# Performance work log

Hardware: AMD Instinct MI355X
Metric: run time of the kernel (lower is better)

Reference implementation:

```python
"""Hybrid diffusion / flow-matching backbone: DEPTH layers with parallel head groups.

Each layer: adaLN-modulated pre-RMSNorm -> ONE combined input projection whose columns
are split among three parallel token mixers (differential attention with QK-norm and
2-D axial rotary, multi-scale centred pooling, Conformer convolution module) -> outputs
concatenated over head groups -> ONE output projection -> gated residual; then an
adaLN-modulated pre-RMSNorm SwiGLU FFN with gated residual.
Context tokens are an un-noised prefix passing through the same layer weights,
modulated by c_ctx; they read only context tokens, latent tokens read context + latent.

Inputs:  x (BATCH, SEQ, D_MODEL), c (BATCH, D_MODEL), ctx (BATCH, CTX_LEN, D_MODEL),
         c_ctx (D_MODEL,), per-layer parameters stacked on a leading DEPTH axis.
Output:  latent stream (BATCH, SEQ, D_MODEL).
"""
import math
import jax, jax.numpy as jnp
from jax import lax

D_MODEL = 1024
BATCH = 2
SEQ = 8192
DEPTH = 4

GRID_W = 64
CTX_LEN = 256

ATTN_HEADS = 4
ATTN_HEAD_DIM = 64
ATTN_V_DIM = 2 * ATTN_HEAD_DIM
ATTN_WIDTH = ATTN_HEADS * ATTN_V_DIM
QK_WIDTH = ATTN_HEADS * 2 * ATTN_HEAD_DIM
POOL_WINDOWS = (2, 4, 8, 16)
POOL_WIDTH = D_MODEL // 4
POOL_GROUP = POOL_WIDTH // len(POOL_WINDOWS)
CONV_WIDTH = D_MODEL // 4
CONV_KERNEL = 31
CONV_PAD = CONV_KERNEL // 2

MIX_WIDTH = ATTN_WIDTH + POOL_WIDTH + CONV_WIDTH
IN_WIDTH = 2 * QK_WIDTH + ATTN_WIDTH + POOL_WIDTH + 2 * CONV_WIDTH
SPLITS = (QK_WIDTH, 2 * QK_WIDTH, 2 * QK_WIDTH + ATTN_WIDTH,
          2 * QK_WIDTH + ATTN_WIDTH + POOL_WIDTH,
          2 * QK_WIDTH + ATTN_WIDTH + POOL_WIDTH + CONV_WIDTH)

FFN_HIDDEN = ((8 * D_MODEL + 3 * 256 - 1) // (3 * 256)) * 256
ROPE_THETA = 10000.0
EPS = 1e-6
BLOCK_Q = 128


def rms_norm(x, g):
    xf = x.astype(jnp.float32)
    y = xf * lax.rsqrt(jnp.mean(xf * xf, axis=-1, keepdims=True) + EPS)
    return (y * g.astype(jnp.float32)).astype(x.dtype)


def layer_norm(x, g, b):
    xf = x.astype(jnp.float32)
    mu = jnp.mean(xf, axis=-1, keepdims=True)
    var = jnp.mean(jnp.square(xf - mu), axis=-1, keepdims=True)
    y = (xf - mu) * lax.rsqrt(var + EPS)
    return (y * g.astype(jnp.float32) + b.astype(jnp.float32)).astype(x.dtype)


def adaln(cond, w_mod, b_mod):
    m = jnp.dot(jax.nn.silu(cond), w_mod) + b_mod
    return jnp.split(m[..., None, :], 6, axis=-1)


def modulate(h, shift, scale):
    return h * (1.0 + scale) + shift


def axial_rope_tables(n_rows):
    row = jnp.repeat(jnp.arange(n_rows), GRID_W).astype(jnp.float32)
    col = jnp.tile(jnp.arange(GRID_W), n_rows).astype(jnp.float32)
    half = ATTN_HEAD_DIM // 2
    inv_freq = ROPE_THETA ** (-jnp.arange(0, half, 2, dtype=jnp.float32) / half)
    ang = jnp.concatenate([row[:, None] * inv_freq, col[:, None] * inv_freq], axis=-1)
    return jnp.cos(ang), jnp.sin(ang)


def apply_rope(x, cos, sin):
    x1 = x[..., 0::2].astype(jnp.float32)
    x2 = x[..., 1::2].astype(jnp.float32)
    y1 = x1 * cos - x2 * sin
    y2 = x1 * sin + x2 * cos
    return jnp.stack([y1, y2], axis=-1).reshape(x.shape).astype(x.dtype)


def project_inputs(h, w_in, q_g, k_g):
    B, L, _ = h.shape
    proj = jnp.einsum('bld,de->ble', h, w_in)
    q, k, v, u_pool, a_conv, b_conv = jnp.split(proj, list(SPLITS), axis=-1)
    q = rms_norm(q.reshape(B, L, ATTN_HEADS, 2, ATTN_HEAD_DIM), q_g).transpose(0, 2, 3, 1, 4)
    k = rms_norm(k.reshape(B, L, ATTN_HEADS, 2, ATTN_HEAD_DIM), k_g).transpose(0, 2, 3, 1, 4)
    v = v.reshape(B, L, ATTN_HEADS, ATTN_V_DIM).transpose(0, 2, 1, 3)
    return q, k, v, u_pool, a_conv, b_conv


def diff_attention(q, k_all, v_all, lam):
    B, H, _, Lq, dh = q.shape
    nb = Lq // BLOCK_Q
    qb = q.reshape(B, H, 2, nb, BLOCK_Q, dh).transpose(3, 0, 1, 2, 4, 5)
    scale = dh ** -0.5

    def one_block(q_blk):
        s = jnp.einsum('bhcqd,bhckd->bhcqk', q_blk, k_all).astype(jnp.float32) * scale
        p = jax.nn.softmax(s, axis=-1)
        a = p[:, :, 0] - lam * p[:, :, 1]
        return jnp.einsum('bhqk,bhkd->bhqd', a.astype(v_all.dtype), v_all)

    o = lax.map(one_block, qb)
    return o.transpose(1, 2, 0, 3, 4).reshape(B, H, Lq, v_all.shape[-1])


def diff_attn_post(o, subln_g, lambda_init):
    B, H, L, dv = o.shape
    o = rms_norm(o, subln_g) * (1.0 - lambda_init)
    return o.transpose(0, 2, 1, 3).reshape(B, L, H * dv)


def multiscale_pool(u):
    B, L, C = u.shape
    uf = u.astype(jnp.float32)
    csum = jnp.concatenate([jnp.zeros((B, 1, C), jnp.float32), jnp.cumsum(uf, axis=1)], axis=1)
    t = jnp.arange(L)
    outs = []
    for gi, w in enumerate(POOL_WINDOWS):
        lo = jnp.clip(t - w // 2, 0, L)
        hi = jnp.clip(t + w - w // 2, 0, L)
        sl = slice(gi * POOL_GROUP, (gi + 1) * POOL_GROUP)
        seg = csum[:, :, sl]
        cnt = (hi - lo).astype(jnp.float32)[None, :, None]
        outs.append((seg[:, hi] - seg[:, lo]) / cnt - uf[:, :, sl])
    return jnp.concatenate(outs, axis=-1).astype(u.dtype)


def pool_mixer(u, pool_w, pool_scale):
    B, L, _ = u.shape
    p = multiscale_pool(u).reshape(B, L, len(POOL_WINDOWS), POOL_GROUP)
    y = jnp.einsum('blgc,gce->blge', p, pool_w).reshape(B, L, POOL_WIDTH)
    return y * pool_scale


def conformer_conv(a, b, dw_w, dw_b, ln_g, ln_b):
    u = a * jax.nn.sigmoid(b)
    y = lax.conv_general_dilated(
        u, dw_w[:, None, :].astype(u.dtype), window_strides=(1,),
        padding=((CONV_PAD, CONV_PAD),), dimension_numbers=('NWC', 'WIO', 'NWC'),
        feature_group_count=CONV_WIDTH)
    y = layer_norm(y + dw_b, ln_g, ln_b)
    return jax.nn.silu(y)


def swiglu(h, w_in, w_out):
    gu = jnp.einsum('bld,de->ble', h, w_in)
    g, u = jnp.split(gu, 2, axis=-1)
    return jnp.einsum('blf,fd->bld', jax.nn.silu(g) * u, w_out)


def setup_inputs(seed: int = 0) -> dict:
    key = jax.random.key(seed)
    ks = jax.random.split(key, 26)
    f32 = jnp.float32
    n = lambda k, s: jax.random.normal(k, s, f32)
    return {
        "x": n(ks[0], (BATCH, SEQ, D_MODEL)),
        "c": n(ks[1], (BATCH, D_MODEL)),
        "ctx": n(ks[2], (BATCH, CTX_LEN, D_MODEL)),
        "c_ctx": n(ks[3], (D_MODEL,)),
        "w_mod": n(ks[4], (DEPTH, D_MODEL, 6 * D_MODEL)) * (0.5 * D_MODEL ** -0.5),
        "b_mod": n(ks[5], (DEPTH, 6 * D_MODEL)) * 0.01,
        "norm1_g": 1.0 + 0.02 * n(ks[6], (DEPTH, D_MODEL)),
        "w_in": n(ks[7], (DEPTH, D_MODEL, IN_WIDTH)) * D_MODEL ** -0.5,
        "q_norm_g": 1.0 + 0.02 * n(ks[8], (DEPTH, ATTN_HEAD_DIM)),
        "k_norm_g": 1.0 + 0.02 * n(ks[9], (DEPTH, ATTN_HEAD_DIM)),
        "lambda_q1": 0.1 * n(ks[10], (DEPTH, ATTN_HEAD_DIM)),
        "lambda_k1": 0.1 * n(ks[11], (DEPTH, ATTN_HEAD_DIM)),
        "lambda_q2": 0.1 * n(ks[12], (DEPTH, ATTN_HEAD_DIM)),
        "lambda_k2": 0.1 * n(ks[13], (DEPTH, ATTN_HEAD_DIM)),
        "subln_g": 1.0 + 0.02 * n(ks[14], (DEPTH, ATTN_V_DIM)),
        "pool_w": n(ks[15], (DEPTH, len(POOL_WINDOWS), POOL_GROUP, POOL_GROUP)) * POOL_GROUP ** -0.5,
        "pool_scale": 1.0 + 0.02 * n(ks[16], (DEPTH, POOL_WIDTH)),
        "conv_dw_w": n(ks[17], (DEPTH, CONV_KERNEL, CONV_WIDTH)) * CONV_KERNEL ** -0.5,
        "conv_dw_b": 0.01 * n(ks[18], (DEPTH, CONV_WIDTH)),
        "conv_ln_g": 1.0 + 0.02 * n(ks[19], (DEPTH, CONV_WIDTH)),
        "conv_ln_b": 0.01 * n(ks[20], (DEPTH, CONV_WIDTH)),
        "w_out": n(ks[21], (DEPTH, MIX_WIDTH, D_MODEL)) * MIX_WIDTH ** -0.5,
        "norm2_g": 1.0 + 0.02 * n(ks[22], (DEPTH, D_MODEL)),
        "w_ffn_in": n(ks[23], (DEPTH, D_MODEL, 2 * FFN_HIDDEN)) * D_MODEL ** -0.5,
        "w_ffn_out": n(ks[24], (DEPTH, FFN_HIDDEN, D_MODEL)) * FFN_HIDDEN ** -0.5,
    }


def reference(x, c, ctx, c_ctx, w_mod, b_mod, norm1_g, w_in, q_norm_g, k_norm_g,
              lambda_q1, lambda_k1, lambda_q2, lambda_k2, subln_g, pool_w, pool_scale,
              conv_dw_w, conv_dw_b, conv_ln_g, conv_ln_b, w_out, norm2_g, w_ffn_in,
              w_ffn_out):
    B, L, _ = x.shape
    rows = L // GRID_W
    cos, sin = axial_rope_tables(rows)
    xc = ctx
    for l in range(DEPTH):
        last = l == DEPTH - 1
        lambda_init = 0.8 - 0.6 * math.exp(-0.3 * l)
        lam = (jnp.exp(jnp.sum(lambda_q1[l] * lambda_k1[l]).astype(jnp.float32))
               - jnp.exp(jnp.sum(lambda_q2[l] * lambda_k2[l]).astype(jnp.float32))
               + lambda_init)
        sh1, sc1, g1, sh2, sc2, g2 = adaln(c, w_mod[l], b_mod[l])
        csh1, csc1, cg1, csh2, csc2, cg2 = adaln(c_ctx, w_mod[l], b_mod[l])

        h = modulate(rms_norm(x, norm1_g[l]), sh1, sc1)
        hc = modulate(rms_norm(xc, norm1_g[l]), csh1, csc1)
        q, k, v, up, ca, cb = project_inputs(h, w_in[l], q_norm_g[l], k_norm_g[l])
        qc, kc, vc, upc, cac, cbc = project_inputs(hc, w_in[l], q_norm_g[l], k_norm_g[l])
        q = apply_rope(q, cos, sin)
        k = apply_rope(k, cos, sin)
        k_all = jnp.concatenate([kc, k], axis=3)
        v_all = jnp.concatenate([vc, v], axis=2)
        attn = diff_attn_post(diff_attention(q, k_all, v_all, lam), subln_g[l], lambda_init)
        pool_o = pool_mixer(up, pool_w[l], pool_scale[l])
        conv_o = conformer_conv(ca, cb, conv_dw_w[l], conv_dw_b[l], conv_ln_g[l], conv_ln_b[l])
        mix = jnp.concatenate([attn, pool_o, conv_o], axis=-1)
        x = x + g1 * jnp.einsum('blm,md->bld', mix, w_out[l])

        x = x + g2 * swiglu(modulate(rms_norm(x, norm2_g[l]), sh2, sc2), w_ffn_in[l], w_ffn_out[l])

        if not last:
            attn_c = diff_attn_post(diff_attention(qc, kc, vc, lam), subln_g[l], lambda_init)
            pool_c = pool_mixer(upc, pool_w[l], pool_scale[l])
            conv_c = conformer_conv(cac, cbc, conv_dw_w[l], conv_dw_b[l], conv_ln_g[l], conv_ln_b[l])
            mix_c = jnp.concatenate([attn_c, pool_c, conv_c], axis=-1)
            xc = xc + cg1 * jnp.einsum('blm,md->bld', mix_c, w_out[l])
            xc = xc + cg2 * swiglu(modulate(rms_norm(xc, norm2_g[l]), csh2, csc2),
                                   w_ffn_in[l], w_ffn_out[l])
    return x
```

## Files before the change

### kernel.hip

```cpp
#include <hip/hip_runtime.h>
#include <hip/hip_cooperative_groups.h>
#include <cstdio>
#include <cstdint>
namespace cg = cooperative_groups;
namespace pg8 {
#define PG8_LAS __attribute__((address_space(3)))
typedef unsigned short bf16_t;
typedef short bf16x8 __attribute__((ext_vector_type(8)));
typedef float f32x4 __attribute__((ext_vector_type(4)));
typedef unsigned u32x4 __attribute__((ext_vector_type(4)));
constexpr int BM = 256, BK = 64, HALF = 128, HTB = HALF * BK * 2  , STAGE_BYTES = 8 * HTB, NXCD = 8, WGM = 8;

__host__ __device__ __forceinline__ int lds_byte(int r, int c) { const int st = (r >> 4) * 2 + (c >> 5), rr = r & 15, cc = c & 31, ob = rr * 64 + cc * 2; return st * 1024 + (ob ^ (((ob >> 9) & 1) << 5)); }
__host__ __device__ __forceinline__ void stage_rc(int b, int& R, int& C) { const int st = b / 1024, sb = b % 1024, swz = sb ^ (((sb >> 9) & 1) << 5); R = (st >> 1) * 16 + swz / 64; C = (st & 1) * 32 + (swz % 64) / 2; }
__host__ __device__ __forceinline__ int perm32(int rho) { const int n = rho >> 4, i = rho & 15; return 8 * (i >> 2) + 4 * n + (i & 3); }

struct Unit { int pm, pn; };
struct Gemm { const bf16_t* A; const bf16_t* Bt; int M, N, K; };

struct StaticOrder {
    int nM, nN, nwg, G, c;
    __host__ __device__ void init(int M, int N, int G_, int c_) { nM = M / BM; nN = N / BM; nwg = nM * nN; G = G_; c = c_; }
    __host__ __device__ bool next(int i, Unit& u) const {
        const long L = (long)i * G + c; if (L >= nwg) return false;
// ... 461 lines not shown
    const int r = lane & 31, h = lane >> 5;
    const int qg = wid & 3, c = wid >> 2;
    const int NT = qbase < CTXL ? (CTXL / 64) : NTK;
    const int qidx = qbase + qg * 32 + r;
    const size_t bh = (size_t)(b * 4 + head);
    const bf16_t* Qc = Qb + (bh * 2 + c) * (LK * 64);
    const unsigned char* K0 = (const unsigned char*)(Kb + (bh * 2) * (LK * 64));
    const unsigned char* V0 = (const unsigned char*)(Vb + bh * (LK * 128));
    const unsigned goff = (unsigned)(wid * 1024 + lane * 16);
    const unsigned ldsb = (unsigned)(size_t)lds;
    constexpr int VRING = 65536;
#define AT_DMA_K(t, slot) do { const unsigned _d = (unsigned)__builtin_amdgcn_readfirstlane((int)(ldsb + (unsigned)((slot) * 16384 + wid * 1024))); \
        glds16s(goff, K0 + (size_t)(t) * 8192, _d); glds16s(goff, K0 + (size_t)(LK * 128) + (size_t)(t) * 8192, _d + 8192u); } while (0)
#define AT_DMA_V(t, slot) do { const unsigned _d = (unsigned)__builtin_amdgcn_readfirstlane((int)(ldsb + (unsigned)(VRING + (slot) * 16384 + wid * 1024))); \
        glds16s(goff, V0 + (size_t)(t) * 16384, _d); glds16s(goff, V0 + (size_t)(t) * 16384 + 8192, _d + 8192u); } while (0)
    AT_DMA_K(0, 0); AT_DMA_V(0, 0); AT_DMA_K(1, 1);
    bf16x8 q[4];
#pragma unroll
    for (int d0 = 0; d0 < 4; ++d0) q[d0] = *(const bf16x8*)(Qc + (size_t)(qidx >> 6) * 4096 + (size_t)(2 * d0 + h) * 512 + (size_t)(qidx & 63) * 8);
    AT_DMA_K(2, 2);
    f32x16 O[4];
#pragma unroll
    for (int d = 0; d < 4; ++d)
#pragma unroll
        for (int i = 0; i < 16; ++i) O[d][i] = 0.f;
    float lsum = 0.f;
    const int koff = c * 8192 + h * 1024 + r * 16;
    const int g1 = (lane >> 4) & 1, qq = (lane & 15) >> 2, pp = lane & 3;
    const int vlo = VRING + 64 * (4 * h + qq) + 16 * (2 * g1 + ((pp >> 1) ^ h)) + 8 * (pp & 1);
    const int vhi = VRING + 2048 + 64 * (4 * h + qq) + 16 * (2 * (g1 ^ 1) + ((pp >> 1) ^ h)) + 8 * (pp & 1);
    bf16x8 kf[8];
#define AT_KLOAD2(j, slot) do { kf[2 * (j)] = *(const LAS bf16x8*)(lds + (slot) * 16384 + koff + (j) * 2048); kf[2 * (j) + 1] = *(const LAS bf16x8*)(lds + (slot) * 16384 + koff + (j) * 2048 + 512); } while (0)
#define AT_VFRAG(dst, vp, n) do { const s16x4 lo_ = tr16((vp) + vlo + ((n) >> 2) * 4096 + ((n) & 3) * 512), hi_ = tr16((vp) + vhi + ((n) >> 2) * 4096 + ((n) & 3) * 512); \
        dst = (bf16x8){lo_[0], lo_[1], lo_[2], lo_[3], hi_[0], hi_[1], hi_[2], hi_[3]}; } while (0)
    f32x16 pA0, pA1, pB0, pB1;
    u32x4 pw0, pw1, pw2, pw3;
    const f32x16 zero16 = {0.f, 0.f, 0.f, 0.f, 0.f, 0.f, 0.f, 0.f, 0.f, 0.f, 0.f, 0.f, 0.f, 0.f, 0.f, 0.f};
    int sl_prev = 0, sl_cur = 0, sl_next = 1;
#define AT_ROT() do { sl_prev = sl_cur; sl_cur = sl_next; sl_next = (sl_next == 2) ? 0 : sl_next + 1; } while (0)
    AT_WAIT_BAR(6);
    AT_KLOAD2(0, 0); AT_KLOAD2(1, 0); AT_KLOAD2(2, 0); AT_KLOAD2(3, 0);
    pA0 = __builtin_amdgcn_mfma_f32_32x32x16_bf16(kf[0], q[0], zero16, 0, 0, 0); pA1 = __builtin_amdgcn_mfma_f32_32x32x16_bf16(kf[1], q[0], zero16, 0, 0, 0);
#pragma unroll
    for (int d0 = 1; d0 < 4; ++d0) { pA0 = __builtin_amdgcn_mfma_f32_32x32x16_bf16(kf[2 * d0], q[d0], pA0, 0, 0, 0); pA1 = __builtin_amdgcn_mfma_f32_32x32x16_bf16(kf[2 * d0 + 1], q[d0], pA1, 0, 0, 0); }
#pragma unroll
    for (int i = 0; i < 16; ++i) { pA0[i] = __builtin_amdgcn_exp2f(pA0[i]); pA1[i] = __builtin_amdgcn_exp2f(pA1[i]); }
    AT_WAIT_BAR(0);
    AT_DMA_K(3, 3); AT_DMA_V(1, 1);
    AT_ROT();
    AT_KLOAD2(0, 1); AT_KLOAD2(1, 1);
    AT_WAIT_BAR(4);
#define AT_PK(P, B) pkbf(P[B], P[B + 1])
#define AT_GAPA(MF, P, B, PW, X, Y) do { MF; sacc = fadd_s(sacc, P[B]); sacc = fadd_s(sacc, P[B + 1]); sacc = fadd_s(sacc, P[B + 2]); sacc = fadd_s(sacc, P[B + 3]); PW.X = AT_PK(P, B); PW.Y = AT_PK(P, B + 2); AT_SB(); } while (0)
#define AT_GAPB(n, C, B) do { if ((n) + 2 < 16) AT_VFRAG(vfr[((n) + 2) % 3], vp_, (n) + 2); \
        O[(n) & 3] = __builtin_amdgcn_mfma_f32_32x32x16_bf16(vfr[(n) % 3], __builtin_bit_cast(bf16x8, pwv[(n) >> 2]), O[(n) & 3], 0, 0, 0); \
        C[B] = __builtin_amdgcn_exp2f(C[B]); C[B + 1] = __builtin_amdgcn_exp2f(C[B + 1]); AT_SB(); } while (0)
#define AT_STEP(C0, C1, P0, P1, t, GK, GV, GL) do { AT_SB(); \
        const LAS unsigned char* vp_ = lds + sl_prev * 16384; float sacc = 0.f; \
        AT_KLOAD2(2, (t) & 3); AT_KLOAD2(3, (t) & 3); AT_SB(); \
        AT_GAPA(C0 = __builtin_amdgcn_mfma_f32_32x32x16_bf16(kf[0], q[0], zero16, 0, 0, 0), P0, 0, pw0, x, y); \
        AT_GAPA(C1 = __builtin_amdgcn_mfma_f32_32x32x16_bf16(kf[1], q[0], zero16, 0, 0, 0), P0, 4, pw0, z, w); \
        AT_GAPA(C0 = __builtin_amdgcn_mfma_f32_32x32x16_bf16(kf[2], q[1], C0, 0, 0, 0), P0, 8, pw1, x, y); \
        AT_GAPA(C1 = __builtin_amdgcn_mfma_f32_32x32x16_bf16(kf[3], q[1], C1, 0, 0, 0), P0, 12, pw1, z, w); \
        AT_GAPA(C0 = __builtin_amdgcn_mfma_f32_32x32x16_bf16(kf[4], q[2], C0, 0, 0, 0), P1, 0, pw2, x, y); \
        AT_GAPA(C1 = __builtin_amdgcn_mfma_f32_32x32x16_bf16(kf[5], q[2], C1, 0, 0, 0), P1, 4, pw2, z, w); \
        bf16x8 vfr[3]; AT_VFRAG(vfr[0], vp_, 0); AT_VFRAG(vfr[1], vp_, 1); AT_SB(); \
        AT_GAPA(C0 = __builtin_amdgcn_mfma_f32_32x32x16_bf16(kf[6], q[3], C0, 0, 0, 0), P1, 8, pw3, x, y); \
        AT_GAPA(C1 = __builtin_amdgcn_mfma_f32_32x32x16_bf16(kf[7], q[3], C1, 0, 0, 0), P1, 12, pw3, z, w); \
        lsum += sacc; \
        if (GK) AT_DMA_K((t) + 3, ((t) + 3) & 3); if (GV) AT_DMA_V((t) + 1, sl_next); \
        const u32x4 pwv[4] = {pw0, pw1, pw2, pw3}; AT_SB(); \
        AT_GAPB(0, C0, 0); AT_GAPB(1, C0, 2); AT_GAPB(2, C0, 4); AT_GAPB(3, C0, 6); \
        if (GL) { AT_KLOAD2(0, ((t) + 1) & 3); AT_SB(); } AT_GAPB(4, C0, 8); \
        if (GL) { AT_KLOAD2(1, ((t) + 1) & 3); AT_SB(); } AT_GAPB(5, C0, 10); \
        AT_GAPB(6, C0, 12); AT_GAPB(7, C0, 14); \
        AT_GAPB(8, C1, 0); AT_GAPB(9, C1, 2); AT_GAPB(10, C1, 4); AT_GAPB(11, C1, 6); AT_GAPB(12, C1, 8); AT_GAPB(13, C1, 10); AT_GAPB(14, C1, 12); AT_GAPB(15, C1, 14); \
    } while (0)
#define AT_ENDW(tt) do { if ((tt) + 3 < NT) { AT_WAIT_BAR(4); } else if ((tt) + 2 < NT) { AT_WAIT_BAR(2); } else { AT_WAIT_BAR(0); } } while (0)
    int t = 1;
    for (; t + 5 < NT; t += 2) {
        AT_STEP(pB0, pB1, pA0, pA1, t, true, true, true);     AT_WAIT_BAR(4); AT_ROT();
        AT_STEP(pA0, pA1, pB0, pB1, t + 1, true, true, true); AT_WAIT_BAR(4); AT_ROT();
    }
    for (; t + 1 < NT; t += 2) {
        AT_STEP(pB0, pB1, pA0, pA1, t, (t + 3 < NT), (t + 1 < NT), (t + 1 < NT));         AT_ENDW(t);     AT_ROT();
        AT_STEP(pA0, pA1, pB0, pB1, t + 1, (t + 4 < NT), (t + 2 < NT), (t + 2 < NT));     AT_ENDW(t + 1); AT_ROT();
    }
    AT_STEP(pB0, pB1, pA0, pA1, NT - 1, false, false, false);
    {
        float sacc = 0.f;
#pragma unroll
        for (int i = 0; i < 16; ++i) sacc += pB0[i] + pB1[i];
        lsum += sacc;
        pw0 = (u32x4){AT_PK(pB0, 0), AT_PK(pB0, 2), AT_PK(pB0, 4), AT_PK(pB0, 6)}; pw1 = (u32x4){AT_PK(pB0, 8), AT_PK(pB0, 10), AT_PK(pB0, 12), AT_PK(pB0, 14)};
        pw2 = (u32x4){AT_PK(pB1, 0), AT_PK(pB1, 2), AT_PK(pB1, 4), AT_PK(pB1, 6)}; pw3 = (u32x4){AT_PK(pB1, 8), AT_PK(pB1, 10), AT_PK(pB1, 12), AT_PK(pB1, 14)};
        const u32x4 pwv[4] = {pw0, pw1, pw2, pw3};
        const LAS unsigned char* vp_ = lds + sl_cur * 16384;
#pragma unroll
        for (int n = 0; n < 16; ++n) { bf16x8 vf_; AT_VFRAG(vf_, vp_, n); O[n & 3] = __builtin_amdgcn_mfma_f32_32x32x16_bf16(vf_, __builtin_bit_cast(bf16x8, pwv[n >> 2]), O[n & 3], 0, 0, 0); }
    }
#undef AT_STEP
#undef AT_GAPA
#undef AT_GAPB
#undef AT_ENDW
#undef AT_PK
#undef AT_ROT
#undef AT_KLOAD2
#undef AT_VFRAG
#undef AT_DMA_K
#undef AT_DMA_V
    asm volatile("s_waitcnt vmcnt(0) lgkmcnt(0)" ::: "memory");
    __builtin_amdgcn_s_barrier();
    asm volatile("" ::: "memory");
    const float lt = lsum + __shfl_xor(lsum, 32);
    int tid_e = threadIdx.x; asm volatile("" : "+v"(tid_e));
    const int lane_e = tid_e & 63, h_e = lane_e >> 5, qidx_e = qbase + qg * 32 + (lane_e & 31);
    LAS float* X = (LAS float*)lds + qg * 4096 + lane_e;
    if (c == 1) {
        const float sc = lam / lt;
#pragma unroll
        for (int d = 0; d < 4; ++d)
#pragma unroll
            for (int i = 0; i < 16; ++i) X[(d * 16 + i) * 64] = O[d][i] * sc;
    }
    asm volatile("s_waitcnt lgkmcnt(0)" ::: "memory");
    __builtin_amdgcn_s_barrier();
    asm volatile("" ::: "memory");
    if (c == 0) {
        const float i0 = 1.f / lt;
        float ss = 0.f;
#pragma unroll
        for (int d = 0; d < 4; ++d)
#pragma unroll
            for (int i = 0; i < 16; ++i) { const float o = O[d][i] * i0 - X[(d * 16 + i) * 64]; O[d][i] = o; ss += o * o; }
        ss += __shfl_xor(ss, 32);
        const float rn = rsqrtf(ss * (1.f / 128.f) + EPSN) * post_scale;
        const int qrow = qbase < CTXL ? (MLAT + b * CTXL + qidx_e) : (b * SEQ + qidx_e - CTXL);
        bf16_t* orow = mix + (size_t)qrow * DM + head * 128;
#pragma unroll
        for (int d = 0; d < 4; ++d)
#pragma unroll
            for (int i4 = 0; i4 < 4; ++i4) {
                const int dv = 32 * d + 8 * i4 + 4 * h_e;
                const f32x4 g = *(const f32x4*)(subg + dv);
                u32x2 w; w.x = pkbf(O[d][4 * i4] * rn * g[0], O[d][4 * i4 + 1] * rn * g[1]); w.y = pkbf(O[d][4 * i4 + 2] * rn * g[2], O[d][4 * i4 + 3] * rn * g[3]);
                *(u32x2*)(orow + dv) = w;
            }
    }
    asm volatile("s_waitcnt vmcnt(0) lgkmcnt(0)" ::: "memory");
    __builtin_amdgcn_s_barrier();
    asm volatile("" ::: "memory");
}

template <int W> __device__ __forceinline__ void pool_win(const float* up, int seq0, int L, int tfirst, int ch, LAS float* Pout) {
    constexpr int LO = W / 2, HI = W - W / 2, NV = 31 + W;
    float u[NV];
#pragma unroll
    for (int j = 0; j < NV; ++j) { const int tt = tfirst - LO + j; u[j] = (tt >= 0 && tt < L) ? up[(size_t)(seq0 + tt) * 256 + ch] : 0.f; }
    float c[NV + 1]; c[0] = 0.f;
#pragma unroll
    for (int j = 0; j < NV; ++j) c[j + 1] = c[j] + u[j];
#pragma unroll
    for (int i = 0; i < 32; ++i) {
        const int t = tfirst + i; int lo = t - LO, hi = t + HI; lo = lo < 0 ? 0 : lo; hi = hi > L ? L : hi;
        Pout[i * 256] = (c[i + W] - c[i]) / (float)(hi - lo) - u[i + LO];
    }
}
__device__ __forceinline__ void pool_unit(LAS unsigned char* lds, const float* upool, const float* pw  , const float* pscale, bf16_t* mix, int row0) {
    int tid_l = threadIdx.x; asm volatile("" : "+v"(tid_l)); const int tid = tid_l, lane = tid & 63, wid = __builtin_amdgcn_readfirstlane(tid >> 6);
    LAS float* P = (LAS float*)lds;
    int seq0, L;
    if (row0 < MLAT) { seq0 = row0 & ~(SEQ - 1); L = SEQ; } else { seq0 = MLAT + ((row0 - MLAT) & ~(CTXL - 1)); L = CTXL; }
    {
        const int g = wid & 3, half = wid >> 2, ch = g * 64 + lane, tfirst = row0 - seq0 + half * 32;
        LAS float* Pout = P + (half * 32) * 256 + ch;
        if (g == 0) pool_win<2>(upool, seq0, L, tfirst, ch, Pout);
        else if (g == 1) pool_win<4>(upool, seq0, L, tfirst, ch, Pout);
        else if (g == 2) pool_win<8>(upool, seq0, L, tfirst, ch, Pout);
        else pool_win<16>(upool, seq0, L, tfirst, ch, Pout);
    }
    __syncthreads();
    {
        const int g = wid & 3, half = wid >> 2;
        float wv[64];
#pragma unroll
        for (int c = 0; c < 64; ++c) wv[c] = pw[(size_t)(g * 64 + c) * 64 + lane];
        const float sc = pscale[g * 64 + lane];
#pragma unroll 2
        for (int i = 0; i < 32; ++i) {
            const int tk = half * 32 + i;
            const LAS f32x4* pr = (const LAS f32x4*)(P + tk * 256 + g * 64);
            float a0 = 0.f, a1 = 0.f, a2 = 0.f, a3 = 0.f;
#pragma unroll
            for (int c4 = 0; c4 < 16; ++c4) { const f32x4 p4 = pr[c4]; a0 += p4[0] * wv[4 * c4]; a1 += p4[1] * wv[4 * c4 + 1]; a2 += p4[2] * wv[4 * c4 + 2]; a3 += p4[3] * wv[4 * c4 + 3]; }
            const float y = ((a0 + a1) + (a2 + a3)) * sc;
            const unsigned bits = pkbf(y, 0.f);
            mix[(size_t)(row0 + tk) * DM + 512 + g * 64 + lane] = (bf16_t)(bits & 0xffffu);
        }
    }
    __syncthreads();
}

__device__ __forceinline__ void conv_unit(LAS unsigned char* lds, const float* uconv, const float* cw  , const float* cb, const float* lng, const float* lnb, bf16_t* mix, int row0) {
    int tid_l = threadIdx.x; asm volatile("" : "+v"(tid_l)); const int tid = tid_l, lane = tid & 63, wid = tid >> 6;
    LAS float* Y = (LAS float*)lds;
    int seq0, L;
    if (row0 < MLAT) { seq0 = row0 & ~(SEQ - 1); L = SEQ; } else { seq0 = MLAT + ((row0 - MLAT) & ~(CTXL - 1)); L = CTXL; }
    {
        const int ch = tid & 255, half = tid >> 8;
        float w[31];
#pragma unroll
        for (int j = 0; j < 31; ++j) w[j] = cw[j * 256 + ch];
        const float bias = cb[ch];
        for (int i8 = 0; i8 < 4; ++i8) {
            const int t0 = row0 - seq0 + half * 32 + i8 * 8;
            float uwin[38];
#pragma unroll
            for (int j = 0; j < 38; ++j) { const int tt = t0 - 15 + j; uwin[j] = (tt >= 0 && tt < L) ? uconv[(size_t)(seq0 + tt) * 256 + ch] : 0.f; }
#pragma unroll
            for (int i = 0; i < 8; ++i) {
                float a = bias;
#pragma unroll
                for (int j = 0; j < 31; ++j) a += uwin[i + j] * w[j];
                Y[(half * 32 + i8 * 8 + i) * 256 + ch] = a;
            }
        }
    }
    __syncthreads();
    {
        const f32x4 g4 = *(const f32x4*)(lng + 4 * lane), b4 = *(const f32x4*)(lnb + 4 * lane);
        for (int i = 0; i < 8; ++i) {
            const int tk = wid * 8 + i;
            const f32x4 y = *(const LAS f32x4*)(Y + tk * 256 + 4 * lane);
            const float mu = wave_sum((y[0] + y[1]) + (y[2] + y[3])) * (1.f / 256.f);
            const f32x4 d = y - mu;
            const float var = wave_sum((d[0] * d[0] + d[1] * d[1]) + (d[2] * d[2] + d[3] * d[3])) * (1.f / 256.f);
            const float rs = rsqrtf(var + EPSN);
            f32x4 z = d * rs * g4 + b4;
#pragma unroll
            for (int j = 0; j < 4; ++j) z[j] = z[j] * sigm(z[j]);
            u32x2 w; w.x = pkbf(z[0], z[1]); w.y = pkbf(z[2], z[3]);
            *(u32x2*)(mix + (size_t)(row0 + tk) * DM + 768 + 4 * lane) = w;
        }
    }
    __syncthreads();
}

__device__ __forceinline__ void ctx_slice_gemm(LAS unsigned char* lds, const bf16_t* A  , const bf16_t* Bt  , int K,
                                               const float* res_ctx, float* dst_ctx, const float* gate2  , const float* ng, const float* nsc2  ,
                                               bf16_t* xg, float* rowsq_next, int blk) {
    int tid_l = threadIdx.x; asm volatile("" : "+v"(tid_l)); const int tid = tid_l, lane = tid & 63, wid = __builtin_amdgcn_readfirstlane(tid >> 6), r = lane & 31, h = lane >> 5;
    const int row0 = (blk >> 5) * 64, col0 = (blk & 31) * 32;
    const int kw = K >> 3, kbeg = wid * kw;
    const bf16_t* a0 = A + (size_t)(MLAT + row0 + r) * K + kbeg + 8 * h;
    const bf16_t* a1 = a0 + (size_t)32 * K;
    const bf16_t* bp = Bt + (size_t)(col0 + r) * K + kbeg + 8 * h;
    f32x16 acc0, acc1;
#pragma unroll
    for (int i = 0; i < 16; ++i) { acc0[i] = 0.f; acc1[i] = 0.f; }
#pragma unroll 4
    for (int k = 0; k < kw; k += 32) {
        const bf16x8 fa0 = *(const bf16x8*)(a0 + k), fa1 = *(const bf16x8*)(a1 + k), fb = *(const bf16x8*)(bp + k);
        const bf16x8 ga0 = *(const bf16x8*)(a0 + k + 16), ga1 = *(const bf16x8*)(a1 + k + 16), gb = *(const bf16x8*)(bp + k + 16);
        acc0 = __builtin_amdgcn_mfma_f32_32x32x16_bf16(fa0, fb, acc0, 0, 0, 0);
        acc1 = __builtin_amdgcn_mfma_f32_32x32x16_bf16(fa1, fb, acc1, 0, 0, 0);
        acc0 = __builtin_amdgcn_mfma_f32_32x32x16_bf16(ga0, gb, acc0, 0, 0, 0);
        acc1 = __builtin_amdgcn_mfma_f32_32x32x16_bf16(ga1, gb, acc1, 0, 0, 0);
    }
    LAS float* part = (LAS float*)lds;
#pragma unroll
    for (int i = 0; i < 16; ++i) { part[((wid * 2 + 0) * 16 + i) * 64 + lane] = acc0[i]; part[((wid * 2 + 1) * 16 + i) * 64 + lane] = acc1[i]; }
    __syncthreads();
    {
        const int sub = wid, g = sub >> 2, q4 = sub & 3, col = col0 + r;
        const float gt = gate2[col];
        const bool nxt = ng != nullptr;
        const float gs = nxt ? ng[col] * (1.f + nsc2[col]) : 0.f;
#pragma unroll
        for (int j = 0; j < 4; ++j) {
            const int i = q4 * 4 + j;
            float s = 0.f;
#pragma unroll
            for (int w = 0; w < 8; ++w) s += part[((w * 2 + g) * 16 + i) * 64 + lane];
            const int rr = row0 + 32 * g + 8 * q4 + 4 * h + j;
            const float x = res_ctx[(size_t)rr * DM + col] + gt * s;
            dst_ctx[(size_t)rr * DM + col] = x;
            if (nxt) {
                xg[(size_t)(MLAT + rr) * DM + col] = (bf16_t)(pkbf(x * gs, 0.f) & 0xffffu);
                float ss = x * x;
                ss += __shfl_xor(ss, 1); ss += __shfl_xor(ss, 2); ss += __shfl_xor(ss, 4); ss += __shfl_xor(ss, 8); ss += __shfl_xor(ss, 16);
                if (r == 0) unsafeAtomicAdd(rowsq_next + MLAT + rr, ss);
            }
        }
    }
    __syncthreads();
}

__device__ __forceinline__ void transpose_item(const float* W, int K, int N, bf16_t* WT, int k0, int n_src, int n_dst, LAS float* scr, int lane) {
#pragma unroll 8
    for (int i = 0; i < 32; ++i) { const int kk = 2 * i + (lane >> 5); scr[kk * 33 + (lane & 31)] = W[(size_t)(k0 + kk) * N + n_src + (lane & 31)]; }
    asm volatile("s_waitcnt lgkmcnt(0)" ::: "memory");
    const int c = lane & 7;
#pragma unroll
    for (int j = 0; j < 4; ++j) {
        const int n = (lane >> 3) + 8 * j; const LAS float* s = scr + (8 * c) * 33 + n;
        u32x4 o; o.x = pkbf(s[0 * 33], s[1 * 33]); o.y = pkbf(s[2 * 33], s[3 * 33]); o.z = pkbf(s[4 * 33], s[5 * 33]); o.w = pkbf(s[6 * 33], s[7 * 33]);
        *(u32x4*)(WT + (size_t)(n_dst + n) * K + k0 + 8 * c) = o;
    }
    asm volatile("s_waitcnt lgkmcnt(0)" ::: "memory");
}

__device__ __forceinline__ void convert_layer(const Params& p, LAS unsigned char* lds, int l, int gwi, int ngw, int lane, int wid) {
    LAS float* scr = (LAS float*)(lds + wid * 16384);
    unsigned char* wl = p.ws + WS_W + (size_t)l * W_LAYER;
    for (int it = gwi; it < 5888; it += ngw) {
        int rr = it;
        if (rr < 1152) { const int kb = rr / 72, nb = rr % 72; transpose_item(p.w_in + (size_t)l * DM * INW, DM, INW, (bf16_t*)(wl + W_IN), 64 * kb, perm_in(32 * nb), 32 * nb, scr, lane); continue; } rr -= 1152;
        if (rr < 512) { const int kb = rr / 32, nb = rr % 32; transpose_item(p.w_out + (size_t)l * DM * DM, DM, DM, (bf16_t*)(wl + W_OUT), 64 * kb, 32 * nb, 32 * nb, scr, lane); continue; } rr -= 512;
        if (rr < 2816) { const int kb = rr / 176, nb = rr % 176; transpose_item(p.w_ffn_in + (size_t)l * DM * FFI, DM, FFI, (bf16_t*)(wl + W_FI), 64 * kb, perm_fi(32 * nb), 32 * nb, scr, lane); continue; } rr -= 2816;
        { const int kb = rr / 32, nb = rr % 32; transpose_item(p.w_ffn_out + (size_t)l * FFH * DM, FFH, DM, (bf16_t*)(wl + W_FO), 64 * kb, 32 * nb, 32 * nb, scr, lane); }
    }
}
__device__ __forceinline__ void bias_rows(const bf16_t* Wt, int N, const float* sh  , float* bias  , int gwi, int ngw, int lane) {
    f32x4 s[3][4];
#pragma unroll
    for (int v = 0; v < 3; ++v)
#pragma unroll
        for (int j = 0; j < 4; ++j) s[v][j] = *(const f32x4*)(sh + v * 6144 + (j >> 1) * 512 + 8 * lane + 4 * (j & 1));
    for (int n = gwi; n < N; n += ngw) {
        const u32x4 w0 = *(const u32x4*)(Wt + (size_t)n * DM + 8 * lane), w1 = *(const u32x4*)(Wt + (size_t)n * DM + 512 + 8 * lane);
        float wf[16];
#pragma unroll
        for (int j = 0; j < 4; ++j) { wf[2 * j] = __uint_as_float(w0[j] << 16); wf[2 * j + 1] = __uint_as_float(w0[j] & 0xffff0000u); wf[8 + 2 * j] = __uint_as_float(w1[j] << 16); wf[8 + 2 * j + 1] = __uint_as_float(w1[j] & 0xffff0000u); }
#pragma unroll
        for (int v = 0; v < 3; ++v) {
            float a = 0.f;
#pragma unroll
            for (int j = 0; j < 16; ++j) a += wf[j] * s[v][j >> 2][j & 3];
            a = wave_sum(a);
            if (lane == 0) bias[(size_t)v * N + n] = a;
        }
    }
}
__device__ __forceinline__ void bias_layer(const Params& p, int l, int gwi, int ngw, int lane) {
    unsigned char* ws = p.ws;
    const float* modl = (const float*)(ws + Z_MOD) + (size_t)(l * 3) * 6144;
    const unsigned char* wl = ws + WS_W + (size_t)l * W_LAYER;
    bias_rows((const bf16_t*)(wl + W_IN), INW, modl, (float*)(ws + Z_BIAS1) + (size_t)(l * 3) * INW, gwi, ngw, lane);
    bias_rows((const bf16_t*)(wl + W_FI), FFI, modl + 3 * DM, (float*)(ws + Z_BIAS2) + (size_t)(l * 3) * FFI, gwi, ngw, lane);
}
__device__ __forceinline__ void phase_p0a(const Params& p, LAS unsigned char* lds) {
    int tid_l = threadIdx.x; asm volatile("" : "+v"(tid_l)); const int tid = tid_l, lane = tid & 63, wid = tid >> 6;
    const int G = gridDim.x, gw = blockIdx.x * 8 + wid, NGW = G * 8;
    unsigned char* ws = p.ws;
    float* MOD = (float*)(ws + Z_MOD);
    {
        const int gt = blockIdx.x * 512 + tid;
        if (gt < 2048) { const int pos = gt >> 4, fi = gt & 15; const float inv = powf(10000.f, -(float)fi * (1.f / 16.f)); const float ang = (float)pos * inv;
            float* rp = (float*)(ws + WS_ROPE); rp[2 * gt] = cosf(ang); rp[2 * gt + 1] = sinf(ang); }
        if (gt >= 2048 && gt < 2048 + DEPTH) { const int l = gt - 2048; float s1 = 0.f, s2 = 0.f;
            for (int i = 0; i < 64; ++i) { s1 += p.lq1[l * 64 + i] * p.lk1[l * 64 + i]; s2 += p.lq2[l * 64 + i] * p.lk2[l * 64 + i]; }
            const float li = 0.8f - 0.6f * expf(-0.3f * (float)l);
            ((float*)(ws + WS_LAM))[l] = expf(s1) - expf(s2) + li; }
    }
    for (int it = gw; it < DEPTH * 24 * 16; it += NGW) {
        const int l = it / 384, rem = it % 384, cgp = rem >> 4, kc = rem & 15, col = cgp * 256 + 4 * lane, k0 = kc * 64;
        f32x4 a0 = {0.f, 0.f, 0.f, 0.f}, a1 = a0, a2 = a0;
        const float* W = p.w_mod + ((size_t)l * DM + k0) * 6144 + col;
#pragma unroll 8
        for (int kk = 0; kk < 64; ++kk) {
            const f32x4 w = *(const f32x4*)(W + (size_t)kk * 6144);
            const float s0 = siluf(p.c[k0 + kk]), s1 = siluf(p.c[DM + k0 + kk]), s2 = siluf(p.c_ctx[k0 + kk]);
            a0 += w * s0; a1 += w * s1; a2 += w * s2;
        }
        if (kc == 0) { const f32x4 bm = *(const f32x4*)(p.b_mod + l * 6144 + col); a0 += bm; a1 += bm; a2 += bm; }
        float* d0 = MOD + (size_t)(l * 3) * 6144 + col;
#pragma unroll
        for (int j = 0; j < 4; ++j) { unsafeAtomicAdd(d0 + j, a0[j]); unsafeAtomicAdd(d0 + 6144 + j, a1[j]); unsafeAtomicAdd(d0 + 2 * 6144 + j, a2[j]); }
    }
    for (int l = 0; l < DEPTH; ++l) convert_layer(p, lds, l, gw, NGW, lane, wid);
}

__device__ __forceinline__ void phase_p0b(const Params& p) {
    int tid_l = threadIdx.x; asm volatile("" : "+v"(tid_l)); const int tid = tid_l, lane = tid & 63, wid = tid >> 6;
    const int G = gridDim.x, gw = blockIdx.x * 8 + wid, NGW = G * 8;
    unsigned char* ws = p.ws;
    const float* MOD = (const float*)(ws + Z_MOD);
    bias_layer(p, 0, gw, NGW, lane);
    bf16_t* XG = (bf16_t*)(ws + WS_XG);
    float* rs = (float*)(ws + Z_ROWSQ);
    for (int row0 = gw; row0 < MALL; row0 += 2 * NGW) {
// ... 205 lines not shown
```

Baseline: 3.859 ms.

## Use MFMA for pool mixing, single-window conv, and batched LayerNorm reductions

The pooled-channel 64x64 mixing is moved from scalar FP32 dot products to bf16 MFMA 32x32x16. Its weights are packed into registers, and the LDS staging buffer gets a padded pitch to avoid bank conflicts. The conv unit loads one 62-tap window per thread instead of four overlapping 38-tap windows, which cuts redundant global loads. The conv LayerNorm computes sum and sum-of-squares in one batched shuffle pass over 8 rows instead of two sequential wave reductions. The pool division also uses a fast reciprocal. The trade-offs are bf16 rounding of the pooled activations and weights, more register pressure, and a one-pass variance that is less numerically stable.

```diff
diff --git a/kernel.hip b/kernel.hip
--- a/kernel.hip
+++ b/kernel.hip
@@ -637,6 +637,7 @@
     asm volatile("" ::: "memory");
 }
 
+constexpr int PPITCH = 260;
 template <int W> __device__ __forceinline__ void pool_win(const float* up, int seq0, int L, int tfirst, int ch, LAS float* Pout) {
     constexpr int LO = W / 2, HI = W - W / 2, NV = 31 + W;
     float u[NV];
@@ -648,7 +649,7 @@
 #pragma unroll
     for (int i = 0; i < 32; ++i) {
         const int t = tfirst + i; int lo = t - LO, hi = t + HI; lo = lo < 0 ? 0 : lo; hi = hi > L ? L : hi;
-        Pout[i * 256] = (c[i + W] - c[i]) / (float)(hi - lo) - u[i + LO];
+        Pout[i * PPITCH] = (c[i + W] - c[i]) * __builtin_amdgcn_rcpf((float)(hi - lo)) - u[i + LO];
     }
 }
 __device__ __forceinline__ void pool_unit(LAS unsigned char* lds, const float* upool, const float* pw  , const float* pscale, bf16_t* mix, int row0) {
@@ -656,31 +657,47 @@
     LAS float* P = (LAS float*)lds;
     int seq0, L;
     if (row0 < MLAT) { seq0 = row0 & ~(SEQ - 1); L = SEQ; } else { seq0 = MLAT + ((row0 - MLAT) & ~(CTXL - 1)); L = CTXL; }
+    const int g = wid & 3, half = wid >> 2;
     {
-        const int g = wid & 3, half = wid >> 2, ch = g * 64 + lane, tfirst = row0 - seq0 + half * 32;
-        LAS float* Pout = P + (half * 32) * 256 + ch;
+        const int ch = g * 64 + lane, tfirst = row0 - seq0 + half * 32;
+        LAS float* Pout = P + (half * 32) * PPITCH + ch;
         if (g == 0) pool_win<2>(upool, seq0, L, tfirst, ch, Pout);
         else if (g == 1) pool_win<4>(upool, seq0, L, tfirst, ch, Pout);
         else if (g == 2) pool_win<8>(upool, seq0, L, tfirst, ch, Pout);
         else pool_win<16>(upool, seq0, L, tfirst, ch, Pout);
     }
+    const int r = lane & 31, h = lane >> 5;
+    bf16x8 bw[4][2];
+#pragma unroll
+    for (int ks = 0; ks < 4; ++ks)
+#pragma unroll
+        for (int nt = 0; nt < 2; ++nt) {
+            const float* wp = pw + (size_t)(g * 64 + 16 * ks + 8 * h) * 64 + 32 * nt + r;
+            u32x4 w; w.x = pkbf(wp[0], wp[64]); w.y = pkbf(wp[128], wp[192]); w.z = pkbf(wp[256], wp[320]); w.w = pkbf(wp[384], wp[448]);
+            bw[ks][nt] = __builtin_bit_cast(bf16x8, w);
+        }
+    const float sc0 = pscale[g * 64 + r], sc1 = pscale[g * 64 + 32 + r];
     __syncthreads();
     {
-        const int g = wid & 3, half = wid >> 2;
-        float wv[64];
-#pragma unroll
-        for (int c = 0; c < 64; ++c) wv[c] = pw[(size_t)(g * 64 + c) * 64 + lane];
-        const float sc = pscale[g * 64 + lane];
-#pragma unroll 2
-        for (int i = 0; i < 32; ++i) {
-            const int tk = half * 32 + i;
-            const LAS f32x4* pr = (const LAS f32x4*)(P + tk * 256 + g * 64);
-            float a0 = 0.f, a1 = 0.f, a2 = 0.f, a3 = 0.f;
-#pragma unroll
-            for (int c4 = 0; c4 < 16; ++c4) { const f32x4 p4 = pr[c4]; a0 += p4[0] * wv[4 * c4]; a1 += p4[1] * wv[4 * c4 + 1]; a2 += p4[2] * wv[4 * c4 + 2]; a3 += p4[3] * wv[4 * c4 + 3]; }
-            const float y = ((a0 + a1) + (a2 + a3)) * sc;
-            const unsigned bits = pkbf(y, 0.f);
-            mix[(size_t)(row0 + tk) * DM + 512 + g * 64 + lane] = (bf16_t)(bits & 0xffffu);
+        f32x16 d0, d1;
+#pragma unroll
+        for (int i = 0; i < 16; ++i) { d0[i] = 0.f; d1[i] = 0.f; }
+        const LAS float* pa = P + (half * 32 + r) * PPITCH + g * 64 + 8 * h;
+#pragma unroll
+        for (int ks = 0; ks < 4; ++ks) {
+            const f32x4 a0 = *(const LAS f32x4*)(pa + 16 * ks), a1 = *(const LAS f32x4*)(pa + 16 * ks + 4);
+            u32x4 w; w.x = pkbf(a0[0], a0[1]); w.y = pkbf(a0[2], a0[3]); w.z = pkbf(a1[0], a1[1]); w.w = pkbf(a1[2], a1[3]);
+            const bf16x8 af = __builtin_bit_cast(bf16x8, w);
+            d0 = __builtin_amdgcn_mfma_f32_32x32x16_bf16(af, bw[ks][0], d0, 0, 0, 0);
+            d1 = __builtin_amdgcn_mfma_f32_32x32x16_bf16(af, bw[ks][1], d1, 0, 0, 0);
+        }
+        bf16_t* ob = mix + (size_t)(row0 + half * 32) * DM + 512 + g * 64 + r;
+#pragma unroll
+        for (int i = 0; i < 16; ++i) {
+            const int tk = (i & 3) + 8 * (i >> 2) + 4 * h;
+            const unsigned bits = pkbf(d0[i] * sc0, d1[i] * sc1);
+            ob[(size_t)tk * DM] = (bf16_t)(bits & 0xffffu);
+            ob[(size_t)tk * DM + 32] = (bf16_t)(bits >> 16);
         }
     }
     __syncthreads();
@@ -693,35 +710,43 @@
     if (row0 < MLAT) { seq0 = row0 & ~(SEQ - 1); L = SEQ; } else { seq0 = MLAT + ((row0 - MLAT) & ~(CTXL - 1)); L = CTXL; }
     {
         const int ch = tid & 255, half = tid >> 8;
+        const int t0 = row0 - seq0 + half * 32;
+        float uwin[62];
+#pragma unroll
+        for (int j = 0; j < 62; ++j) { const int tt = t0 - 15 + j; uwin[j] = (tt >= 0 && tt < L) ? uconv[(size_t)(seq0 + tt) * 256 + ch] : 0.f; }
         float w[31];
 #pragma unroll
         for (int j = 0; j < 31; ++j) w[j] = cw[j * 256 + ch];
         const float bias = cb[ch];
-        for (int i8 = 0; i8 < 4; ++i8) {
-            const int t0 = row0 - seq0 + half * 32 + i8 * 8;
-            float uwin[38];
-#pragma unroll
-            for (int j = 0; j < 38; ++j) { const int tt = t0 - 15 + j; uwin[j] = (tt >= 0 && tt < L) ? uconv[(size_t)(seq0 + tt) * 256 + ch] : 0.f; }
-#pragma unroll
-            for (int i = 0; i < 8; ++i) {
-                float a = bias;
-#pragma unroll
-                for (int j = 0; j < 31; ++j) a += uwin[i + j] * w[j];
-                Y[(half * 32 + i8 * 8 + i) * 256 + ch] = a;
-            }
+#pragma unroll
+        for (int i = 0; i < 32; ++i) {
+            float a = bias;
+#pragma unroll
+            for (int j = 0; j < 31; ++j) a += uwin[i + j] * w[j];
+            Y[(half * 32 + i) * 256 + ch] = a;
         }
     }
     __syncthreads();
     {
         const f32x4 g4 = *(const f32x4*)(lng + 4 * lane), b4 = *(const f32x4*)(lnb + 4 * lane);
+        f32x4 y[8]; float s1[8], s2[8];
+#pragma unroll
+        for (int i = 0; i < 8; ++i) {
+            y[i] = *(const LAS f32x4*)(Y + (wid * 8 + i) * 256 + 4 * lane);
+            s1[i] = (y[i][0] + y[i][1]) + (y[i][2] + y[i][3]);
+            s2[i] = (y[i][0] * y[i][0] + y[i][1] * y[i][1]) + (y[i][2] * y[i][2] + y[i][3] * y[i][3]);
+        }
+#pragma unroll
+        for (int o = 1; o < 64; o <<= 1)
+#pragma unroll
+            for (int i = 0; i < 8; ++i) { s1[i] += __shfl_xor(s1[i], o); s2[i] += __shfl_xor(s2[i], o); }
+#pragma unroll
         for (int i = 0; i < 8; ++i) {
             const int tk = wid * 8 + i;
-            const f32x4 y = *(const LAS f32x4*)(Y + tk * 256 + 4 * lane);
-            const float mu = wave_sum((y[0] + y[1]) + (y[2] + y[3])) * (1.f / 256.f);
-            const f32x4 d = y - mu;
-            const float var = wave_sum((d[0] * d[0] + d[1] * d[1]) + (d[2] * d[2] + d[3] * d[3])) * (1.f / 256.f);
+            const float mu = s1[i] * (1.f / 256.f);
+            const float var = fmaxf(s2[i] * (1.f / 256.f) - mu * mu, 0.f);
             const float rs = rsqrtf(var + EPSN);
-            f32x4 z = d * rs * g4 + b4;
+            f32x4 z = (y[i] - mu) * rs * g4 + b4;
 #pragma unroll
             for (int j = 0; j < 4; ++j) z[j] = z[j] * sigm(z[j]);
             u32x2 w; w.x = pkbf(z[0], z[1]); w.y = pkbf(z[2], z[3]);
```

New measurement: 3.686 ms. 1.05x faster.
